# Optimization experiments

Measured on AMD Instinct MI355X. Metric: run time of the kernel, lower is better.

The kernel has to match this reference:

```python
"""Hybrid decoder block: parallel gated token mixers (chunked causal gMLP spatial gating + MoBA block-sparse attention), SwiGLU FFN, adaLN conditioning.

Inputs:
  x : (BATCH, SEQ, D_MODEL) float32 residual stream
  c : (BATCH, D_MODEL) float32 per-sequence conditioning vector
  per-layer parameters stacked along a leading DEPTH axis
Output:
  (BATCH, SEQ, D_MODEL) float32, final-RMSNormed residual stream.
"""
import math
import jax, jax.numpy as jnp
from jax import lax
import numpy as np

D_MODEL = 1024
BATCH = 4
SEQ = 4096
DEPTH = 1

GMLP_CHUNK = 128
GMLP_GROUPS = 8
GMLP_WIDTH = D_MODEL
GMLP_GROUP_DIM = GMLP_WIDTH // GMLP_GROUPS
MOBA_HEADS = 8
MOBA_HEAD_DIM = 128
MOBA_WIDTH = MOBA_HEADS * MOBA_HEAD_DIM
MOBA_BLOCK = 256
MOBA_TOPK = 3
MOBA_Q_CHUNK = 32
FFN_HIDDEN = int(math.ceil(8 * D_MODEL / 3 / 256) * 256)
IN_SPLITS = (GMLP_WIDTH, GMLP_WIDTH, MOBA_WIDTH, MOBA_WIDTH, MOBA_WIDTH, D_MODEL, D_MODEL)
IN_WIDTH = sum(IN_SPLITS)
N_MOD = 6
EPS = 1e-6
NEG = -1e30


def _rmsnorm(x, g):
    xf = x.astype(jnp.float32)
    y = xf * lax.rsqrt(jnp.mean(xf * xf, axis=-1, keepdims=True) + EPS)
    return (y * g.astype(jnp.float32)).astype(x.dtype)


def _layernorm(x, g, b):
    xf = x.astype(jnp.float32)
    mu = jnp.mean(xf, axis=-1, keepdims=True)
    var = jnp.mean(jnp.square(xf - mu), axis=-1, keepdims=True)
    y = (xf - mu) * lax.rsqrt(var + EPS)
    return (y * g.astype(jnp.float32) + b.astype(jnp.float32)).astype(x.dtype)


def _modulate(h, shift, scale):
    return h * (1 + scale[:, None, :]) + shift[:, None, :]


def _spatial_gating(u, v, ln_g, ln_b, w_s, b_s):
    """Causal chunked gMLP SGU: u * (W_s v + b) inside 128-position chunks, per channel group.
    u, v: (B, S, GMLP_WIDTH); w_s: (G, T, T); b_s: (G, T)."""
    B_, S_, _ = v.shape
    v = _layernorm(v, ln_g, ln_b)
    nc = S_ // GMLP_CHUNK
    vg = v.reshape(B_, nc, GMLP_CHUNK, GMLP_GROUPS, GMLP_GROUP_DIM)
    causal = jnp.tril(jnp.ones((GMLP_CHUNK, GMLP_CHUNK), dtype=bool))
    w = w_s * causal.astype(w_s.dtype)[None]
    mixed = jnp.einsum('gts,bcsgd->bctgd', w, vg) + b_s.T[None, None, :, :, None]
    return u * mixed.reshape(B_, S_, GMLP_WIDTH)


def _moba_attention(q, k, v):
    """MoBA: each query picks top-k fully-past key blocks by q . mean(k_block), plus its own
    block (causal), and attends over the gathered blocks. q, k, v: (B, S, H, HD)."""
    B_, S_, H_, hd = q.shape
    bh = B_ * H_
    nb = -(-S_ // MOBA_BLOCK)
    pad = nb * MOBA_BLOCK - S_
    qh = q.transpose(0, 2, 1, 3).reshape(bh, S_, hd)
    kh = jnp.pad(k.transpose(0, 2, 1, 3).reshape(bh, S_, hd), ((0, 0), (0, pad), (0, 0)))
    vh = jnp.pad(v.transpose(0, 2, 1, 3).reshape(bh, S_, hd), ((0, 0), (0, pad), (0, 0)))
    kb = kh.reshape(bh, nb, MOBA_BLOCK, hd)
    vb = vh.reshape(bh, nb, MOBA_BLOCK, hd)
    kbar = jnp.mean(kb.astype(jnp.float32), axis=2)
    topk = min(MOBA_TOPK, nb)
    scale = hd ** -0.5
    blk_ids = jnp.arange(nb)
    gather_blocks = jax.vmap(lambda blocks, idx: blocks[idx])

    def chunk(ci):
        start = ci * MOBA_Q_CHUNK
        qc = lax.dynamic_slice_in_dim(qh, start, MOBA_Q_CHUNK, axis=1)
        t = start + jnp.arange(MOBA_Q_CHUNK)
        qblk = start // MOBA_BLOCK
        gate = jnp.einsum('nqd,nbd->nqb', qc.astype(jnp.float32), kbar)
        gate = jnp.where((blk_ids < qblk)[None, None, :], gate, NEG)
        _, idx = lax.top_k(gate, topk)
        valid = idx < qblk
        k_sel = gather_blocks(kb, idx)
        v_sel = gather_blocks(vb, idx)
        s_sel = jnp.einsum('nqd,nqjkd->nqjk', qc, k_sel).astype(jnp.float32) * scale
        s_sel = jnp.where(valid[..., None], s_sel, NEG).reshape(bh, MOBA_Q_CHUNK, topk * MOBA_BLOCK)
        k_own = lax.dynamic_slice_in_dim(kh, qblk * MOBA_BLOCK, MOBA_BLOCK, axis=1)
        v_own = lax.dynamic_slice_in_dim(vh, qblk * MOBA_BLOCK, MOBA_BLOCK, axis=1)
        s_own = jnp.einsum('nqd,nkd->nqk', qc, k_own).astype(jnp.float32) * scale
        kpos = qblk * MOBA_BLOCK + jnp.arange(MOBA_BLOCK)
        s_own = jnp.where((kpos[None, :] <= t[:, None])[None], s_own, NEG)
        p = jax.nn.softmax(jnp.concatenate([s_sel, s_own], axis=-1), axis=-1)
        p_sel = p[..., :topk * MOBA_BLOCK].reshape(bh, MOBA_Q_CHUNK, topk, MOBA_BLOCK).astype(v.dtype)
        p_own = p[..., topk * MOBA_BLOCK:].astype(v.dtype)
        return (jnp.einsum('nqjk,nqjkd->nqd', p_sel, v_sel)
                + jnp.einsum('nqk,nkd->nqd', p_own, v_own))

    out = lax.map(chunk, jnp.arange(S_ // MOBA_Q_CHUNK))
    out = out.transpose(1, 0, 2, 3).reshape(B_, H_, S_, hd).transpose(0, 2, 1, 3)
    return out.reshape(B_, S_, H_ * hd)


def setup_inputs(seed: int = 0) -> dict:
    key = jax.random.key(seed)
    ks = jax.random.split(key, 20)
    f32 = jnp.float32
    L, D = DEPTH, D_MODEL
    nrm = lambda k, shape, s: (jax.random.normal(k, shape, f32) * s)
    return {
        "x": nrm(ks[0], (BATCH, SEQ, D), 1.0),
        "c": nrm(ks[1], (BATCH, D), 1.0),
        "w_ada": nrm(ks[2], (L, D, N_MOD * D), 0.5 * D ** -0.5),
        "b_ada": nrm(ks[3], (L, N_MOD * D), 0.01),
        "norm_mix_g": 1.0 + nrm(ks[4], (L, D), 0.02),
        "w_in": nrm(ks[5], (L, D, IN_WIDTH), D ** -0.5),
        "ln_v_g": 1.0 + nrm(ks[6], (L, GMLP_WIDTH), 0.02),
        "ln_v_b": nrm(ks[7], (L, GMLP_WIDTH), 0.01),
        "w_spatial": nrm(ks[8], (L, GMLP_GROUPS, GMLP_CHUNK, GMLP_CHUNK), GMLP_CHUNK ** -0.5),
        "b_spatial": 1.0 + nrm(ks[9], (L, GMLP_GROUPS, GMLP_CHUNK), 0.01),
        "w_proj_a": nrm(ks[10], (L, GMLP_WIDTH, D), GMLP_WIDTH ** -0.5),
        "w_proj_b": nrm(ks[11], (L, MOBA_WIDTH, D), MOBA_WIDTH ** -0.5),
        "w_out": nrm(ks[12], (L, D, D), D ** -0.5),
        "norm_ffn_g": 1.0 + nrm(ks[13], (L, D), 0.02),
        "w_ffn_gate": nrm(ks[14], (L, D, FFN_HIDDEN), D ** -0.5),
        "w_ffn_up": nrm(ks[15], (L, D, FFN_HIDDEN), D ** -0.5),
        "w_ffn_down": nrm(ks[16], (L, FFN_HIDDEN, D), FFN_HIDDEN ** -0.5),
        "norm_final_g": 1.0 + nrm(ks[17], (D,), 0.02),
    }


def reference(x, c, w_ada, b_ada, norm_mix_g, w_in, ln_v_g, ln_v_b, w_spatial, b_spatial,
              w_proj_a, w_proj_b, w_out, norm_ffn_g, w_ffn_gate, w_ffn_up, w_ffn_down,
              norm_final_g):
    B_, S_, D = x.shape
    split_pts = list(np.cumsum(IN_SPLITS)[:-1])
    c_act = jax.nn.silu(c)
    for l in range(DEPTH):
        mod = c_act @ w_ada[l] + b_ada[l]
        sh_m, sc_m, g_m, sh_f, sc_f, g_f = jnp.split(mod, N_MOD, axis=-1)

        h = _modulate(_rmsnorm(x, norm_mix_g[l]), sh_m, sc_m)
        proj = h @ w_in[l]
        uv_u, uv_v, q, k, v, gate_a, gate_b = jnp.split(proj, split_pts, axis=-1)
        y_a = _spatial_gating(jax.nn.gelu(uv_u), jax.nn.gelu(uv_v),
                              ln_v_g[l], ln_v_b[l], w_spatial[l], b_spatial[l])
        y_b = _moba_attention(q.reshape(B_, S_, MOBA_HEADS, MOBA_HEAD_DIM),
                              k.reshape(B_, S_, MOBA_HEADS, MOBA_HEAD_DIM),
                              v.reshape(B_, S_, MOBA_HEADS, MOBA_HEAD_DIM))
        merged = (jax.nn.sigmoid(gate_a) * (y_a @ w_proj_a[l])
                  + jax.nn.sigmoid(gate_b) * (y_b @ w_proj_b[l]))
        x = x + g_m[:, None, :] * (merged @ w_out[l])

        h = _modulate(_rmsnorm(x, norm_ffn_g[l]), sh_f, sc_f)
        ff = (jax.nn.silu(h @ w_ffn_gate[l]) * (h @ w_ffn_up[l])) @ w_ffn_down[l]
        x = x + g_f[:, None, :] * ff
    return _rmsnorm(x, norm_final_g)
```

## Files before the change

kernel.hip:

```cpp
#include <hip/hip_runtime.h>
#include <hip/hip_cooperative_groups.h>
#include <cstdio>
#include <cstdint>
namespace cg = cooperative_groups;

#define LAS __attribute__((address_space(3)))
typedef unsigned short bf16_t;
typedef short bf16x8 __attribute__((ext_vector_type(8)));
typedef short s16x4 __attribute__((ext_vector_type(4)));
typedef float f32x4 __attribute__((ext_vector_type(4)));
typedef float f32x2 __attribute__((ext_vector_type(2)));
typedef float f32x16 __attribute__((ext_vector_type(16)));
typedef unsigned u32x4 __attribute__((ext_vector_type(4)));
typedef unsigned u32x2 __attribute__((ext_vector_type(2)));

#ifndef MK_N_LAUNCHES
#define MK_N_LAUNCHES 1
#endif

constexpr int D_MODEL = 1024, BATCH = 4, SEQ = 4096, M_TOK = BATCH * SEQ;
constexpr int IN_WIDTH = 7168, FFN_H = 2816, N_MOD6 = 6 * D_MODEL;
constexpr float EPS = 1e-6f;
constexpr float QSCALE = 0.08838834764831845f * 1.4426950408889634f;
constexpr float NEGB = -1.0e30f;
// ... 136 lines not shown
#pragma unroll
                for (int bj = 0; bj < 2; ++bj)
#pragma unroll
                    for (int n = 0; n < 2; ++n) { const f32x4 bs = *(const f32x4*)(base + off + bj * HALF + n * 16);
                        *(f32x4*)(out + off + bj * HALF + n * 16) = bs + g4[bj][n] * acc[ai][bj][m][n]; } }
    }
};

struct EpiSwiglu {
    static constexpr bool PERM = true, HAS_MID = false;
    bf16_t* out;
    __device__ __forceinline__ void mid(Acc&, const Unit&, int, int, int, int) const {}
    __device__ __forceinline__ void operator()(Acc& acc, const Unit& u, int wr, int wc, int fr, int fq) const {
        asm volatile("" : "+v"(fr), "+v"(fq));
        const int row0 = u.pm * BM + wr * 64 + fr, col0 = u.pn * HALF + wc * 32 + 8 * fq;
#pragma unroll
        for (int ai = 0; ai < 2; ++ai)
#pragma unroll
            for (int m = 0; m < 4; ++m) { bf16_t* rowp = out + (size_t)(row0 + ai * HALF + m * 16) * FFN_H + col0;
                float r[8];
#pragma unroll
                for (int n = 0; n < 2; ++n)
#pragma unroll
                    for (int i = 0; i < 4; ++i) { const float g = acc[ai][0][m][n][i], up = acc[ai][1][m][n][i];
                        r[4 * n + i] = g * fast_rcp(1.f + fast_exp2(-1.4426950409f * g)) * up; }
                u32x4 w; w.x = cvt_pk_bf16(r[0], r[1]); w.y = cvt_pk_bf16(r[2], r[3]); w.z = cvt_pk_bf16(r[4], r[5]); w.w = cvt_pk_bf16(r[6], r[7]);
                *(u32x4*)rowp = w; }
    }
};

template <class Epi, class Sched, bool ALIGN_EPI, bool SP2>
__device__ __forceinline__ void gemm_phase(LAS unsigned char* lds, const Gemm g, const Sched& S, const Epi& E) {
    const int tid = fresh_tid(), wid = __builtin_amdgcn_readfirstlane(tid >> 6), lane = tid & 63, wr = wid >> 2, wc = wid & 3, fr = lane & 15, fq = lane >> 4;
    const int K = g.K, nt = K / BK;
    unsigned voffA[2], voffB[2];
#pragma unroll
    for (int i = 0; i < 2; ++i) { int R, C; stage_rc(tid * 16 + i * 8192, R, C); const int Rb = Epi::PERM ? ((R & ~31) + perm32(R & 31)) : R;
        voffA[i] = (unsigned)(R * K + C) * 2u; voffB[i] = (unsigned)(Rb * K + C) * 2u; }
    const size_t kstep = (size_t)(BK * 2);
    const size_t hstep = (size_t)HALF * K * 2;
    const size_t tstep = 2 * hstep;
    const unsigned ldsw = (unsigned)wid * 1024u;
    const int aoff = lds_byte(wr * 64 + fr, fq * 8), boff = lds_byte(wc * 32 + fr, fq * 8);
#define PG8_SA(b, h) (((b) * 2 + (h)) * HTB)
#define PG8_SB(b, h) ((4 + (b) * 2 + (h)) * HTB)
#define PG8_STAGE(bufoff, gbase, voff) do { _Pragma("unroll") for (int _i = 0; _i < 2; ++_i) \
        __builtin_amdgcn_global_load_lds((const unsigned*)((const char*)(gbase) + (voff)[_i]), (LAS unsigned*)(lds + (bufoff) + ldsw + _i * 8192), 16, 0, 0); } while (0)
#define PG8_LDA(dst, b, h) do { _Pragma("unroll") for (int m = 0; m < 4; ++m) _Pragma("unroll") for (int k = 0; k < 2; ++k) dst[m][k] = *(const LAS bf16x8*)(lds + PG8_SA(b, h) + aoff + m * 2048 + k * 1024); } while (0)
#define PG8_LDB(dst, b, h) do { _Pragma("unroll") for (int n = 0; n < 2; ++n) _Pragma("unroll") for (int k = 0; k < 2; ++k) dst[n][k] = *(const LAS bf16x8*)(lds + PG8_SB(b, h) + boff + n * 2048 + k * 1024); } while (0)
#define PG8_MMA(ai, bj, At, Bt) do { __builtin_amdgcn_s_setprio(1); _Pragma("unroll") for (int m = 0; m < 4; ++m) _Pragma("unroll") for (int n = 0; n < 2; ++n) _Pragma("unroll") for (int k = 0; k < 2; ++k) \
        acc[ai][bj][m][n] = __builtin_amdgcn_mfma_f32_16x16x32_bf16(Bt[n][k], At[m][k], acc[ai][bj][m][n], 0, 0, 0); __builtin_amdgcn_s_setprio(0); } while (0)
#define PG8_WAIT_V(n) asm volatile("s_waitcnt vmcnt(" #n ")" ::: "memory")
#define PG8_WAIT_L(n) asm volatile("s_waitcnt lgkmcnt(" #n ")" ::: "memory")
#define PG8_BAR __builtin_amdgcn_s_barrier()
#define PG8_SCHED __builtin_amdgcn_sched_barrier(0)
    Unit cur, nxt; int ui = 0;
    if (!S.next(0, cur)) return;
    Acc acc;
#pragma unroll
    for (int a = 0; a < 2; ++a)
#pragma unroll
        for (int b = 0; b < 2; ++b)
#pragma unroll
            for (int m = 0; m < 4; ++m)
#pragma unroll
                for (int n = 0; n < 2; ++n) acc[a][b][m][n] = (f32x4){0.f, 0.f, 0.f, 0.f};
    bf16x8 At[4][2], B0[2][2], B1[2][2];
    const char* cA = (const char*)g.A + (size_t)cur.pm * tstep; const char* cB = (const char*)g.Bt + (size_t)cur.pn * tstep;
    if constexpr (SP2) {
        PG8_STAGE(PG8_SB(0, 0), cB, voffB); PG8_STAGE(PG8_SB(0, 1), cB + hstep, voffB); PG8_STAGE(PG8_SA(0, 0), cA, voffA); PG8_STAGE(PG8_SA(0, 1), cA + hstep, voffA);
        if (wr == 1) PG8_BAR;
        PG8_WAIT_V(2); PG8_BAR;
        PG8_STAGE(PG8_SB(1, 0), cB + kstep, voffB); PG8_STAGE(PG8_SA(1, 0), cA + kstep, voffA); PG8_STAGE(PG8_SB(1, 1), cB + hstep + kstep, voffB);
        PG8_WAIT_V(6); PG8_BAR;
    } else {
        PG8_STAGE(PG8_SB(0, 0), cB, voffB); PG8_STAGE(PG8_SA(0, 0), cA, voffA); PG8_STAGE(PG8_SB(0, 1), cB + hstep, voffB); PG8_STAGE(PG8_SA(0, 1), cA + hstep, voffA);
        if (wr == 1) PG8_BAR;
        PG8_WAIT_V(4); PG8_BAR;
        PG8_STAGE(PG8_SB(1, 0), cB + kstep, voffB); PG8_STAGE(PG8_SA(1, 0), cA + kstep, voffA); PG8_STAGE(PG8_SB(1, 1), cB + hstep + kstep, voffB);
        PG8_WAIT_V(6); PG8_BAR;
    }
    for (;;) {
        const bool has_next = S.next(ui + 1, nxt);
        const char* nA = has_next ? (const char*)g.A + (size_t)nxt.pm * tstep : cA; const char* nB = has_next ? (const char*)g.Bt + (size_t)nxt.pn * tstep : cB;
        for (int t = 0; t < nt; t += 2) {
            if constexpr (Epi::HAS_MID) { if (t == (nt >> 1)) E.mid(acc, cur, wr, wc, fr, fq); }
            const bool last = (t == nt - 2);
            const char* a1 = cA + (size_t)(t + 1) * kstep;
            const char* a2 = last ? nA : cA + (size_t)(t + 2) * kstep; const char* b2 = last ? nB : cB + (size_t)(t + 2) * kstep;
            const char* a3 = a2 + kstep; const char* b3 = b2 + kstep;
            if constexpr (SP2) {
            PG8_LDB(B0, 0, 0); PG8_LDB(B1, 0, 1); PG8_SCHED; PG8_LDA(At, 0, 0); PG8_STAGE(PG8_SA(1, 1), a1 + hstep, voffA);
            PG8_WAIT_V(8); PG8_WAIT_L(0); PG8_BAR; PG8_MMA(0, 0, At, B0); PG8_MMA(0, 1, At, B1); PG8_BAR; PG8_SCHED;
            PG8_LDA(At, 0, 1); PG8_STAGE(PG8_SB(0, 0), b2, voffB); PG8_STAGE(PG8_SB(0, 1), b2 + hstep, voffB); PG8_STAGE(PG8_SA(0, 0), a2, voffA);
            PG8_WAIT_V(8); PG8_WAIT_L(0); PG8_BAR; PG8_MMA(1, 0, At, B0); PG8_MMA(1, 1, At, B1); PG8_BAR; PG8_SCHED;
            PG8_LDB(B0, 1, 0); PG8_LDB(B1, 1, 1); PG8_SCHED; PG8_LDA(At, 1, 0); PG8_STAGE(PG8_SA(0, 1), a2 + hstep, voffA);
            PG8_WAIT_V(8); PG8_WAIT_L(0); PG8_BAR; PG8_MMA(0, 0, At, B0); PG8_MMA(0, 1, At, B1); PG8_BAR; PG8_SCHED;
            PG8_LDA(At, 1, 1); PG8_STAGE(PG8_SB(1, 0), b3, voffB); PG8_STAGE(PG8_SB(1, 1), b3 + hstep, voffB); PG8_STAGE(PG8_SA(1, 0), a3, voffA);
            PG8_WAIT_V(8); PG8_WAIT_L(0); PG8_BAR; PG8_MMA(1, 0, At, B0); PG8_MMA(1, 1, At, B1); PG8_BAR; PG8_SCHED;
            } else {
            PG8_LDB(B0, 0, 0); PG8_SCHED; PG8_LDA(At, 0, 0); PG8_STAGE(PG8_SA(1, 1), a1 + hstep, voffA);
            PG8_WAIT_L(8); PG8_BAR; PG8_WAIT_L(0); PG8_MMA(0, 0, At, B0); PG8_BAR; PG8_SCHED;
            PG8_LDB(B1, 0, 1); PG8_STAGE(PG8_SB(0, 0), b2, voffB);
            PG8_BAR; PG8_WAIT_L(0); PG8_MMA(0, 1, At, B1); PG8_BAR;
            PG8_LDA(At, 0, 1); PG8_STAGE(PG8_SA(0, 0), a2, voffA);
            PG8_BAR; PG8_WAIT_L(0); PG8_MMA(1, 0, At, B0); PG8_BAR; PG8_SCHED;
            PG8_STAGE(PG8_SB(0, 1), b2 + hstep, voffB);
            PG8_WAIT_V(6); PG8_BAR; PG8_MMA(1, 1, At, B1); PG8_BAR;
            PG8_LDB(B0, 1, 0); PG8_SCHED; PG8_LDA(At, 1, 0); PG8_STAGE(PG8_SA(0, 1), a2 + hstep, voffA);
            PG8_WAIT_L(8); PG8_BAR; PG8_WAIT_L(0); PG8_MMA(0, 0, At, B0); PG8_BAR; PG8_SCHED;
            PG8_LDB(B1, 1, 1); PG8_STAGE(PG8_SB(1, 0), b3, voffB);
            PG8_BAR; PG8_WAIT_L(0); PG8_MMA(0, 1, At, B1); PG8_BAR;
            PG8_LDA(At, 1, 1); PG8_STAGE(PG8_SA(1, 0), a3, voffA);
            PG8_BAR; PG8_WAIT_L(0); PG8_MMA(1, 0, At, B0); PG8_BAR; PG8_SCHED;
            PG8_STAGE(PG8_SB(1, 1), b3 + hstep, voffB);
            PG8_WAIT_V(6); PG8_BAR; PG8_MMA(1, 1, At, B1); PG8_BAR;
            }
        }
        if constexpr (ALIGN_EPI) { if (wr == 0) PG8_BAR; }
        E(acc, cur, wr, wc, fr, fq);
        if (!has_next) break;
#pragma unroll
        for (int a = 0; a < 2; ++a)
#pragma unroll
            for (int b = 0; b < 2; ++b)
#pragma unroll
                for (int m = 0; m < 4; ++m)
#pragma unroll
                    for (int n = 0; n < 2; ++n) acc[a][b][m][n] = (f32x4){0.f, 0.f, 0.f, 0.f};
        cur = nxt; cA = nA; cB = nB; ++ui;
        if constexpr (ALIGN_EPI) { if (wr == 1) PG8_BAR; }
    }
    PG8_WAIT_V(0);
    if constexpr (!ALIGN_EPI) { if (wr == 0) PG8_BAR; }
    PG8_BAR;
#undef PG8_SA
#undef PG8_SB
#undef PG8_STAGE
#undef PG8_LDA
#undef PG8_LDB
#undef PG8_MMA
#undef PG8_WAIT_V
#undef PG8_WAIT_L
#undef PG8_BAR
#undef PG8_SCHED
}
}

constexpr size_t MiB = 1u << 20;
constexpr size_t WS_MODP = 0;
constexpr size_t WS_MODF = 1536 * 1024;
constexpr size_t WS_KPART = WS_MODF + 128 * 1024;
constexpr size_t WS_WSP = WS_KPART + 512 * 1024;
constexpr size_t WS_WIN = 3 * MiB;
constexpr size_t WS_WAB = 17 * MiB;
constexpr size_t WS_WOUT = 21 * MiB;
constexpr size_t WS_WGU = 23 * MiB;
constexpr size_t WS_WD = 34 * MiB;
constexpr size_t WS_H = 40 * MiB;
constexpr size_t WS_YCAT = 72 * MiB;
constexpr size_t WS_K = 136 * MiB;
constexpr size_t WS_VV = 168 * MiB;
constexpr size_t WS_V1 = 200 * MiB;
constexpr size_t WS_END = 232 * MiB;
static_assert(WS_WSP + 256 * 1024 <= WS_WIN && WS_WD + (size_t)1024 * 2816 * 2 <= WS_H && WS_YCAT + (size_t)M_TOK * FFN_H * 2 <= WS_VV, "ws map");

constexpr int LDS_BYTES = 147456;
constexpr int NPHASE = 10;

__device__ __forceinline__ void p0_transpose_item(const float* W, int N, bf16_t* WT, int dpitch, int dkoff, int drow0, int kb, int nb, LAS float* scr, int lane) {
    const int k0 = 64 * kb, n0 = 32 * nb;
#pragma unroll 8
    for (int i = 0; i < 32; ++i) { const int kk = 2 * i + (lane >> 5); scr[kk * 33 + (lane & 31)] = W[(size_t)(k0 + kk) * N + n0 + (lane & 31)]; }
    asm volatile("s_waitcnt lgkmcnt(0)" ::: "memory");
    const int c = lane & 7;
#pragma unroll
    for (int j = 0; j < 4; ++j) { const int n = (lane >> 3) + 8 * j; const LAS float* s = scr + (8 * c) * 33 + n;
        u32x4 o; o.x = cvt_pk_bf16(s[0 * 33], s[1 * 33]); o.y = cvt_pk_bf16(s[2 * 33], s[3 * 33]); o.z = cvt_pk_bf16(s[4 * 33], s[5 * 33]); o.w = cvt_pk_bf16(s[6 * 33], s[7 * 33]);
        *(u32x4*)(WT + (size_t)(drow0 + n) * dpitch + dkoff + k0 + 8 * c) = o; }
    asm volatile("s_waitcnt lgkmcnt(0)" ::: "memory");
}

template <bool OUT_BF16>
__device__ __forceinline__ void rms_row(const float* xrow, const LAS float* Av, const LAS float* Bv, void* orow, int lane) {
    const f32x4* xr = (const f32x4*)xrow + lane;
    f32x4 v[4]; float s = 0.f;
#pragma unroll
    for (int j = 0; j < 4; ++j) { v[j] = xr[64 * j]; s += (v[j].x * v[j].x + v[j].y * v[j].y) + (v[j].z * v[j].z + v[j].w * v[j].w); }
    const float rstd = 1.0f / sqrtf(wave_sum(s) * (1.f / D_MODEL) + EPS);
#pragma unroll
    for (int j = 0; j < 4; ++j) {
        const f32x4 a = *(const LAS f32x4*)(Av + 4 * lane + 256 * j); f32x4 y = v[j] * rstd * a;
        if (Bv) y += *(const LAS f32x4*)(Bv + 4 * lane + 256 * j);
        if (OUT_BF16) { u32x2 w; w.x = cvt_pk_bf16(y.x, y.y); w.y = cvt_pk_bf16(y.z, y.w); *((u32x2*)orow + lane + 64 * j) = w; }
        else *((f32x4*)orow + lane + 64 * j) = y;
    }
}

__device__ __forceinline__ unsigned off_b(unsigned row, unsigned ch) { return 256u * row + 16u * (ch ^ (((row & 3u) << 2) | ((row >> 2) & 3u))); }
__device__ __forceinline__ unsigned tr_addr(unsigned lane, unsigned c, unsigned ks, unsigned t) {
    const unsigned h = lane >> 5, blk = (lane >> 4) & 1, q = (lane & 15) >> 2, p = lane & 3;
    return off_b(16 * ks + 8 * h + 4 * t + q, 4 * c + 2 * blk + (p >> 1)) + 8 * (p & 1);
}
__device__ __forceinline__ s16x4 tr_read(const LAS unsigned char* p) { return __builtin_bit_cast(s16x4, __builtin_amdgcn_ds_read_tr16_b64_v4i16((LAS s16x4*)p)); }
__device__ __forceinline__ bf16x8 tr_pair(const LAS unsigned char* base, unsigned lane, unsigned c, unsigned ks) {
    const s16x4 lo = tr_read(base + tr_addr(lane, c, ks, 0)), hi = tr_read(base + tr_addr(lane, c, ks, 1));
    return (bf16x8){lo[0], lo[1], lo[2], lo[3], hi[0], hi[1], hi[2], hi[3]};
}

__device__ __forceinline__ void attn_unit(LAS unsigned char* lds, int b, int h, int qblk, bf16_t* ycat, const bf16_t* Kb, const bf16_t* Vb, const float* kpart) {
    const int tid = fresh_tid(), lane = tid & 63, w = __builtin_amdgcn_readfirstlane(tid >> 6), q = lane & 31, hi = lane >> 5;
    const size_t rowbase = (size_t)b * SEQ;
    LAS float* kbar = (LAS float*)(lds + 65536);
    const unsigned qoff = (unsigned)((rowbase + (size_t)qblk * 256 + 32 * w + q) * 2048 + 1024 + h * 128);
#define Qp (ycat + qoff)
    bf16x8 qr[8];
#pragma unroll
    for (int s = 0; s < 8; ++s) qr[s] = *(const bf16x8*)(Qp + 16 * s + 8 * hi);
    for (int idx = tid; idx < qblk * 128; idx += 512) { const int j = idx >> 7, d = idx & 127; const float* kp = kpart + (size_t)((b * 16 + j) * 2) * 1024 + h * 128 + d; kbar[idx] = (kp[0] + kp[1024]) * (1.f / 256.f); }
    __syncthreads();
    float t1 = -3.0e38f, t2 = -3.0e38f, t3 = -3.0e38f; unsigned b1 = 0u, b2 = 0u, b3 = 0u;
#pragma unroll 1
    for (int j = 0; j < qblk; ++j) {
        float s0 = 0.f, s1 = 0.f;
#pragma unroll
        for (int s = 0; s < 8; ++s) {
            const f32x4 k0 = *(const LAS f32x4*)(kbar + j * 128 + 16 * s + 8 * hi), k1 = *(const LAS f32x4*)(kbar + j * 128 + 16 * s + 8 * hi + 4);
            const u32x4 qw = __builtin_bit_cast(u32x4, qr[s]);
            s0 += bf_lo(qw.x) * k0[0]; s1 += bf_hi(qw.x) * k0[1]; s0 += bf_lo(qw.y) * k0[2]; s1 += bf_hi(qw.y) * k0[3];
            s0 += bf_lo(qw.z) * k1[0]; s1 += bf_hi(qw.z) * k1[1]; s0 += bf_lo(qw.w) * k1[2]; s1 += bf_hi(qw.w) * k1[3];
        }
        const float part = s0 + s1;
        const float gj = part + __shfl_xor(part, 32);
        const unsigned bj = 1u << j;
        const bool c1 = gj > t1, c2 = gj > t2, c3 = gj > t3;
        t3 = c2 ? t2 : (c3 ? gj : t3); b3 = c2 ? b2 : (c3 ? bj : b3);
        t2 = c1 ? t1 : (c2 ? gj : t2); b2 = c1 ? b1 : (c2 ? bj : b2);
        t1 = c1 ? gj : t1;             b1 = c1 ? bj : b1;
    }
    const unsigned sel = b1 | b2 | b3;
    const int srow = tid >> 3, sch = (tid & 7) * 2;
    const unsigned st_off0 = (unsigned)(srow >> 5) * 8192u + off_b(srow & 31, sch), st_off1 = (unsigned)(srow >> 5) * 8192u + off_b(srow & 31, sch + 1);
    const unsigned kvoff = (unsigned)((rowbase + srow) * 1024 + h * 128 + sch * 8);
    const int NT = 4 * (qblk + 1);
    u32x4 kr0, kr1, vr0, vr1;
#define KVROW(ti) ((ti) < 4 ? (unsigned)qblk * 256u + 64u * (unsigned)(ti) : (unsigned)((ti) - 4) * 64u)
#define LOADT(ti) do { const unsigned ro_ = kvoff + KVROW(ti) * 1024u; kr0 = *(const u32x4*)(Kb + ro_); kr1 = *(const u32x4*)(Kb + ro_ + 8); vr0 = *(const u32x4*)(Vb + ro_); vr1 = *(const u32x4*)(Vb + ro_ + 8); } while (0)
#define STORET(buf) do { LAS unsigned char* kb_ = lds + (buf) * 32768; *(LAS u32x4*)(kb_ + st_off0) = kr0; *(LAS u32x4*)(kb_ + st_off1) = kr1; *(LAS u32x4*)(kb_ + 16384 + st_off0) = vr0; *(LAS u32x4*)(kb_ + 16384 + st_off1) = vr1; } while (0)
    LOADT(0); STORET(0);
    __syncthreads();
    const unsigned pr = (unsigned)((q & 19) | ((q & 4) << 1) | ((q & 8) >> 1));
    const unsigned kx = ((pr & 3u) << 2) | ((pr >> 2) & 3u), krow = 256u * pr;
    float m_run = NEGB, l_run = 0.f;
    f32x16 o[4];
#pragma unroll
    for (int c = 0; c < 4; ++c)
#pragma unroll
        for (int r = 0; r < 16; ++r) o[c][r] = 0.f;
    for (int ti = 0; ti < NT; ++ti) {
        const bool more = (ti + 1 < NT);
        if (more) LOADT(ti + 1);
        __builtin_amdgcn_sched_barrier(0);
        const LAS unsigned char* Kt = lds + (ti & 1) * 32768; const LAS unsigned char* Vt = Kt + 16384;
        const bool own = ti < 4;
        bool lane_on = true, active = true;
        if (own) active = (w >= 2 * ti);
        else { lane_on = ((sel >> ((ti - 4) >> 2)) & 1u) != 0u; active = __any(lane_on) != 0; }
        if (active) {
            unsigned kx_ = kx, ln_ = (unsigned)lane;
            asm volatile("" : "+v"(kx_), "+v"(ln_));
            f32x16 p0, p1;
#pragma unroll
            for (int r = 0; r < 16; ++r) { p0[r] = 0.f; p1[r] = 0.f; }
#pragma unroll
            for (int s = 0; s < 8; ++s) {
                const unsigned ka = krow + 16u * ((unsigned)(2 * s + hi) ^ kx_);
                const bf16x8 a0 = *(const LAS bf16x8*)(Kt + ka), a1 = *(const LAS bf16x8*)(Kt + 8192 + ka);
                p0 = __builtin_amdgcn_mfma_f32_32x32x16_bf16(a0, qr[s], p0, 0, 0, 0);
                p1 = __builtin_amdgcn_mfma_f32_32x32x16_bf16(a1, qr[s], p1, 0, 0, 0);
                if (s & 1) __builtin_amdgcn_sched_barrier(0);
            }
            if (own) {
                if (w < 2 * ti + 2) { const int basek = 64 * ti + 8 * hi - (32 * w + q);
#pragma unroll
                    for (int r = 0; r < 16; ++r) { const int dk = basek + 16 * (r >> 3) + (r & 7); if (dk > 0) p0[r] = NEGB; if (dk + 32 > 0) p1[r] = NEGB; } }
            } else if (!lane_on) {
#pragma unroll
                for (int r = 0; r < 16; ++r) { p0[r] = NEGB; p1[r] = NEGB; }
            }
            float mx = fmaxf(p0[0], p1[0]);
#pragma unroll
            for (int r = 1; r < 16; ++r) mx = fmaxf(mx, fmaxf(p0[r], p1[r]));
            mx = fmaxf(mx, __shfl_xor(mx, 32));
            const float mn = fmaxf(m_run, mx), alpha = fast_exp2(m_run - mn);
            m_run = mn;
            float rs = 0.f;
#pragma unroll
            for (int r = 0; r < 16; ++r) { p0[r] = fast_exp2(p0[r] - mn); p1[r] = fast_exp2(p1[r] - mn); rs += p0[r] + p1[r]; }
            l_run = l_run * alpha + rs;
#pragma unroll
            for (int c = 0; c < 4; ++c)
#pragma unroll
                for (int r = 0; r < 16; ++r) o[c][r] *= alpha;
            bf16x8 pk[4];
            { u32x4 t0, t1, t2, t3;
              t0.x = cvt_pk_bf16(p0[0], p0[1]); t0.y = cvt_pk_bf16(p0[2], p0[3]); t0.z = cvt_pk_bf16(p0[4], p0[5]); t0.w = cvt_pk_bf16(p0[6], p0[7]);
              t1.x = cvt_pk_bf16(p0[8], p0[9]); t1.y = cvt_pk_bf16(p0[10], p0[11]); t1.z = cvt_pk_bf16(p0[12], p0[13]); t1.w = cvt_pk_bf16(p0[14], p0[15]);
              t2.x = cvt_pk_bf16(p1[0], p1[1]); t2.y = cvt_pk_bf16(p1[2], p1[3]); t2.z = cvt_pk_bf16(p1[4], p1[5]); t2.w = cvt_pk_bf16(p1[6], p1[7]);
              t3.x = cvt_pk_bf16(p1[8], p1[9]); t3.y = cvt_pk_bf16(p1[10], p1[11]); t3.z = cvt_pk_bf16(p1[12], p1[13]); t3.w = cvt_pk_bf16(p1[14], p1[15]);
              pk[0] = __builtin_bit_cast(bf16x8, t0); pk[1] = __builtin_bit_cast(bf16x8, t1); pk[2] = __builtin_bit_cast(bf16x8, t2); pk[3] = __builtin_bit_cast(bf16x8, t3); }
            __builtin_amdgcn_sched_barrier(0);
#pragma unroll
            for (int c = 0; c < 4; ++c) {
#pragma unroll
                for (int ks = 0; ks < 4; ++ks) {
                    const bf16x8 vf = tr_pair(Vt + (ks >> 1) * 8192, ln_, (unsigned)c, (unsigned)(ks & 1));
                    o[c] = __builtin_amdgcn_mfma_f32_32x32x16_bf16(vf, pk[ks], o[c], 0, 0, 0);
                }
                __builtin_amdgcn_sched_barrier(0);
            }
        }
        __builtin_amdgcn_sched_barrier(0);
        if (more) STORET((ti + 1) & 1);
        __syncthreads();
    }
#undef KVROW
#undef LOADT
#undef STORET
    const float lt = l_run + __shfl_xor(l_run, 32), inv = 1.0f / lt;
#pragma unroll
    for (int c = 0; c < 4; ++c)
#pragma unroll
        for (int g4 = 0; g4 < 4; ++g4) {
            u32x2 wv; wv.x = cvt_pk_bf16(o[c][4 * g4] * inv, o[c][4 * g4 + 1] * inv); wv.y = cvt_pk_bf16(o[c][4 * g4 + 2] * inv, o[c][4 * g4 + 3] * inv);
            *(u32x2*)(Qp + 32 * c + 8 * g4 + 4 * hi) = wv;
        }
#undef Qp
}

__device__ __forceinline__ void gmlp_unit(LAS unsigned char* lds, int b, int chunk, int gh, bf16_t* ycat, const bf16_t* V1, const bf16_t* Wsp, const float* ln_g, const float* ln_b, const float* b_sp) {
    const int tid = fresh_tid(), lane = tid & 63, w = __builtin_amdgcn_readfirstlane(tid >> 6), hi = lane >> 5;
    const size_t R0 = (size_t)b * SEQ + (size_t)chunk * 128;
    LAS unsigned char* VN = lds;
    LAS unsigned char* WS = lds + 32768;
    LAS float* stats = (LAS float*)(lds + 65536);
    for (int i = 0; i < 16; ++i) {
        const int row = 16 * w + i;
        const bf16_t* vr = V1 + (R0 + row) * 1024;
        const u32x4 a = *(const u32x4*)(vr + lane * 8), c = *(const u32x4*)(vr + 512 + lane * 8);
        float x[16];
        x[0] = bf_lo(a.x); x[1] = bf_hi(a.x); x[2] = bf_lo(a.y); x[3] = bf_hi(a.y); x[4] = bf_lo(a.z); x[5] = bf_hi(a.z); x[6] = bf_lo(a.w); x[7] = bf_hi(a.w);
        x[8] = bf_lo(c.x); x[9] = bf_hi(c.x); x[10] = bf_lo(c.y); x[11] = bf_hi(c.y); x[12] = bf_lo(c.z); x[13] = bf_hi(c.z); x[14] = bf_lo(c.w); x[15] = bf_hi(c.w);
        float s = 0.f;
#pragma unroll
        for (int k = 0; k < 16; ++k) s += x[k];
        const float mean = wave_sum(s) * (1.f / 1024.f);
        float s2 = 0.f;
#pragma unroll
        for (int k = 0; k < 16; ++k) { const float d = x[k] - mean; s2 += d * d; }
        const float rstd = 1.0f / sqrtf(wave_sum(s2) * (1.f / 1024.f) + EPS);
        if (lane == 0) { stats[2 * row] = mean; stats[2 * row + 1] = rstd; }
    }
    __syncthreads();
    const int wt = w & 3, wd = w >> 2, tl = lane & 31;
    const int ch = tid & 15;
    for (int gi = 0; gi < 4; ++gi) {
        const int g = 4 * gh + gi;
        const f32x4 lg0 = *(const f32x4*)(ln_g + g * 128 + ch * 8), lg1 = *(const f32x4*)(ln_g + g * 128 + ch * 8 + 4);
        const f32x4 lb0 = *(const f32x4*)(ln_b + g * 128 + ch * 8), lb1 = *(const f32x4*)(ln_b + g * 128 + ch * 8 + 4);
#pragma unroll
        for (int i = 0; i < 4; ++i) {
            const int row = (tid >> 4) + 32 * i;
            const u32x4 a = *(const u32x4*)(V1 + (R0 + row) * 1024 + g * 128 + ch * 8);
            const float mean = stats[2 * row], rstd = stats[2 * row + 1];
            f32x4 x0 = (f32x4){bf_lo(a.x), bf_hi(a.x), bf_lo(a.y), bf_hi(a.y)}, x1 = (f32x4){bf_lo(a.z), bf_hi(a.z), bf_lo(a.w), bf_hi(a.w)};
            x0 = (x0 - mean) * rstd * lg0 + lb0; x1 = (x1 - mean) * rstd * lg1 + lb1;
            u32x4 o; o.x = cvt_pk_bf16(x0[0], x0[1]); o.y = cvt_pk_bf16(x0[2], x0[3]); o.z = cvt_pk_bf16(x1[0], x1[1]); o.w = cvt_pk_bf16(x1[2], x1[3]);
            *(LAS u32x4*)(VN + (row >> 5) * 8192 + off_b(row & 31, ch)) = o;
            const u32x4 wv = *(const u32x4*)(Wsp + ((size_t)g * 128 + row) * 128 + ch * 8);
            *(LAS u32x4*)(WS + (row >> 5) * 8192 + off_b(row & 31, ch)) = wv;
        }
        __syncthreads();
        f32x16 acc[2];
#pragma unroll
        for (int c = 0; c < 2; ++c)
#pragma unroll
            for (int r = 0; r < 16; ++r) acc[c][r] = 0.f;
#pragma unroll
        for (int ks = 0; ks < 8; ++ks) {
            if (ks <= 2 * wt + 1) {
                const bf16x8 wf = *(const LAS bf16x8*)(WS + wt * 8192 + off_b(tl, 2 * ks + hi));
#pragma unroll
                for (int c = 0; c < 2; ++c) {
                    const bf16x8 vf = tr_pair(VN + (ks >> 1) * 8192, (unsigned)lane, (unsigned)(2 * wd + c), (unsigned)(ks & 1));
                    acc[c] = __builtin_amdgcn_mfma_f32_32x32x16_bf16(vf, wf, acc[c], 0, 0, 0);
                }
            }
        }
        const int t = 32 * wt + tl; const float bs = b_sp[g * 128 + t];
        bf16_t* up = ycat + (R0 + t) * 2048 + g * 128 + 64 * wd + 4 * hi;
#pragma unroll
        for (int c = 0; c < 2; ++c)
#pragma unroll
            for (int g4 = 0; g4 < 4; ++g4) {
                u32x2* p = (u32x2*)(up + 32 * c + 8 * g4); const u32x2 uu = *p;
                u32x2 wv; wv.x = cvt_pk_bf16(bf_lo(uu.x) * (acc[c][4 * g4] + bs), bf_hi(uu.x) * (acc[c][4 * g4 + 1] + bs));
                wv.y = cvt_pk_bf16(bf_lo(uu.y) * (acc[c][4 * g4 + 2] + bs), bf_hi(uu.y) * (acc[c][4 * g4 + 3] + bs));
                *p = wv;
            }
        __syncthreads();
    }
}

struct Args { const float* in[18]; float* out; unsigned char* ws; int ph_lo, ph_hi; };

__global__ void __launch_bounds__(512, 2) fwd_megakernel(Args args) {
    extern __shared__ __attribute__((aligned(16))) unsigned char lds_raw[];
    LAS unsigned char* lds = (LAS unsigned char*)lds_raw;
    const int G = gridDim.x, bx = blockIdx.x;
    const int vcu = (G % 8 == 0) ? (bx % 8) * (G / 8) + bx / 8 : bx;
    const int lo = args.ph_lo, hi = args.ph_hi;
    unsigned char* ws = args.ws;
    const float* x = args.in[0]; const float* cvec = args.in[1]; const float* w_ada = args.in[2]; const float* b_ada = args.in[3];
    const float* norm_mix_g = args.in[4]; const float* w_in = args.in[5]; const float* ln_v_g = args.in[6]; const float* ln_v_b = args.in[7];
    const float* w_spatial = args.in[8]; const float* b_spatial = args.in[9]; const float* w_proj_a = args.in[10]; const float* w_proj_b = args.in[11];
    const float* w_out = args.in[12]; const float* norm_ffn_g = args.in[13]; const float* w_ffn_gate = args.in[14]; const float* w_ffn_up = args.in[15];
    const float* w_ffn_down = args.in[16]; const float* norm_final_g = args.in[17];
    float* out = args.out;
    float* modp = (float*)(ws + WS_MODP); float* modf = (float*)(ws + WS_MODF); float* kpart = (float*)(ws + WS_KPART);
    bf16_t* Wsp = (bf16_t*)(ws + WS_WSP); bf16_t* Win_t = (bf16_t*)(ws + WS_WIN); bf16_t* Wab_t = (bf16_t*)(ws + WS_WAB); bf16_t* Wout_t = (bf16_t*)(ws + WS_WOUT);
    bf16_t* Wgu_t = (bf16_t*)(ws + WS_WGU); bf16_t* Wd_t = (bf16_t*)(ws + WS_WD);
    bf16_t* Hb = (bf16_t*)(ws + WS_H); bf16_t* Ycat = (bf16_t*)(ws + WS_YCAT); bf16_t* Kbuf = (bf16_t*)(ws + WS_K); bf16_t* Vbuf = (bf16_t*)(ws + WS_VV); bf16_t* V1 = (bf16_t*)(ws + WS_V1);
    bf16_t* Merged = Hb; bf16_t* H2 = V1; bf16_t* HF = Ycat;
    bf16_t* GA = (bf16_t*)out; bf16_t* GB = GA + (size_t)M_TOK * 1024;
    cg::grid_group grid = cg::this_grid();
#define IN(k) (lo <= (k) && (k) < hi)
#define SEAM(k) do { if (IN(k) && IN((k) + 1)) grid.sync(); } while (0)

    if (IN(0)) {
        const int tid = fresh_tid(), lane = tid & 63, wave = __builtin_amdgcn_readfirstlane(tid >> 6);
        LAS float* scr = (LAS float*)(lds + wave * 16384);
        const int gw = vcu * 8 + wave, NGW = G * 8;
        constexpr int I_IN = 16 * 224, I_P = 16 * 32, I_F = 16 * 88, I_D = 44 * 32;
        constexpr int NITEMS = I_IN + 3 * I_P + 2 * I_F + I_D;
        for (int it = gw; it < NITEMS; it += NGW) {
            int r = it;
            if (r < I_IN) { p0_transpose_item(w_in, IN_WIDTH, Win_t, 1024, 0, 32 * (r % 224), r / 224, r % 224, scr, lane); continue; } r -= I_IN;
            if (r < I_P) { p0_transpose_item(w_proj_a, 1024, Wab_t, 2048, 0, 32 * (r % 32), r / 32, r % 32, scr, lane); continue; } r -= I_P;
            if (r < I_P) { p0_transpose_item(w_proj_b, 1024, Wab_t, 2048, 1024, 32 * (r % 32), r / 32, r % 32, scr, lane); continue; } r -= I_P;
            if (r < I_P) { p0_transpose_item(w_out, 1024, Wout_t, 1024, 0, 32 * (r % 32), r / 32, r % 32, scr, lane); continue; } r -= I_P;
            if (r < I_F) { const int nb = r % 88, n0 = 32 * nb; p0_transpose_item(w_ffn_gate, FFN_H, Wgu_t, 1024, 0, (n0 >> 7) * 256 + (n0 & 127), r / 88, nb, scr, lane); continue; } r -= I_F;
            if (r < I_F) { const int nb = r % 88, n0 = 32 * nb; p0_transpose_item(w_ffn_up, FFN_H, Wgu_t, 1024, 0, (n0 >> 7) * 256 + 128 + (n0 & 127), r / 88, nb, scr, lane); continue; } r -= I_F;
            p0_transpose_item(w_ffn_down, 1024, Wd_t, FFN_H, 0, 32 * (r % 32), r / 32, r % 32, scr, lane);
        }
        { const int gt = (vcu * 512 + tid);
          if (gt < 16384) { const int e0 = gt * 8, t = (e0 >> 7) & 127, s0 = e0 & 127;
              const f32x4 a = *(const f32x4*)(w_spatial + e0), c = *(const f32x4*)(w_spatial + e0 + 4);
              float v[8] = {a[0], a[1], a[2], a[3], c[0], c[1], c[2], c[3]};
#pragma unroll
              for (int k = 0; k < 8; ++k) if (s0 + k > t) v[k] = 0.f;
              u32x4 o; o.x = cvt_pk_bf16(v[0], v[1]); o.y = cvt_pk_bf16(v[2], v[3]); o.z = cvt_pk_bf16(v[4], v[5]); o.w = cvt_pk_bf16(v[6], v[7]);
              *(u32x4*)(Wsp + e0) = o; } }
        for (int it = gw; it < 96 * 16; it += NGW) {
            const int jg = it % 96, kc = it / 96, j = jg * 64 + lane, k0 = kc * 64;
            float cv[4], ac[4];
#pragma unroll
            for (int bb = 0; bb < 4; ++bb) { const float c = cvec[bb * 1024 + k0 + lane]; cv[bb] = c / (1.f + __expf(-c)); ac[bb] = 0.f; }
#pragma unroll 16
            for (int kk = 0; kk < 64; ++kk) {
                const float wv = w_ada[(size_t)(k0 + kk) * N_MOD6 + j];
#pragma unroll
                for (int bb = 0; bb < 4; ++bb) ac[bb] += __uint_as_float(__builtin_amdgcn_readlane(__float_as_uint(cv[bb]), kk)) * wv;
            }
#pragma unroll
            for (int bb = 0; bb < 4; ++bb) modp[(size_t)(kc * 4 + bb) * N_MOD6 + j] = ac[bb];
        }
    }
    SEAM(0);

    if (IN(1)) {
        const int tid = fresh_tid(), lane = tid & 63, wave = __builtin_amdgcn_readfirstlane(tid >> 6);
        LAS float* Av = (LAS float*)lds; LAS float* Bv = Av + 1024;
        for (int chk = bx; chk < 256; chk += G) {
            const int b = chk >> 6;
            for (int c = tid; c < 1024; c += 512) {
                float sh = b_ada[c], sc = b_ada[1024 + c];
#pragma unroll
                for (int kc = 0; kc < 16; ++kc) { sh += modp[(size_t)(kc * 4 + b) * N_MOD6 + c]; sc += modp[(size_t)(kc * 4 + b) * N_MOD6 + 1024 + c]; }
                Av[c] = norm_mix_g[c] * (1.f + sc); Bv[c] = sh;
            }
            if (tid < 96) { const int idx = chk * 96 + tid, bb = idx / N_MOD6, j = idx % N_MOD6; float s = b_ada[j];
#pragma unroll
                for (int kc = 0; kc < 16; ++kc) s += modp[(size_t)(kc * 4 + bb) * N_MOD6 + j];
                modf[idx] = s; }
            __syncthreads();
            for (int i = 0; i < 8; ++i) { const size_t row = (size_t)chk * 64 + wave * 8 + i; rms_row<true>(x + row * 1024, Av, Bv, Hb + row * 1024, lane); }
            __syncthreads();
        }
    }
    SEAM(1);

    if (IN(2)) {
        pg8::Gemm g{Hb, Win_t, M_TOK, IN_WIDTH, 1024}; pg8::StaticOrder S; S.init(M_TOK, IN_WIDTH, G, bx);
        pg8::EpiIn E{Ycat, V1, Kbuf, Vbuf, GA, GB, kpart};
        pg8::gemm_phase<pg8::EpiIn, pg8::StaticOrder, true, true>(lds, g, S, E);
    }
    SEAM(2);

    if (IN(3)) {
        for (int v = vcu; v < 256; v += G) {
            const int bh = v >> 3, s = v & 7;
            attn_unit(lds, bh >> 3, bh & 7, 15 - s, Ycat, Kbuf, Vbuf, kpart);
            attn_unit(lds, bh >> 3, bh & 7, s, Ycat, Kbuf, Vbuf, kpart);
            gmlp_unit(lds, v >> 6, (v >> 1) & 31, v & 1, Ycat, V1, Wsp, ln_v_g, ln_v_b, b_spatial);
        }
    }
    SEAM(3);

    if (IN(4)) {
        pg8::Gemm g{Ycat, Wab_t, M_TOK, 1024, 2048}; pg8::StaticOrder S; S.init(M_TOK, 1024, G, bx);
        pg8::EpiMerged E{GA, GB, Merged};
        pg8::gemm_phase<pg8::EpiMerged, pg8::StaticOrder, true, true>(lds, g, S, E);
    }
    SEAM(4);

    if (IN(5)) {
        pg8::Gemm g{Merged, Wout_t, M_TOK, 1024, 1024}; pg8::StaticOrder S; S.init(M_TOK, 1024, G, bx);
        pg8::EpiResid E{x, out, modf + 2 * 1024};
        pg8::gemm_phase<pg8::EpiResid, pg8::StaticOrder, true, true>(lds, g, S, E);
    }
    SEAM(5);

    if (IN(6)) {
        const int tid = fresh_tid(), lane = tid & 63, wave = __builtin_amdgcn_readfirstlane(tid >> 6);
        LAS float* Av = (LAS float*)lds; LAS float* Bv = Av + 1024;
        for (int chk = bx; chk < 256; chk += G) {
            const int b = chk >> 6;
            for (int c = tid; c < 1024; c += 512) { Av[c] = norm_ffn_g[c] * (1.f + modf[b * N_MOD6 + 4 * 1024 + c]); Bv[c] = modf[b * N_MOD6 + 3 * 1024 + c]; }
            __syncthreads();
            for (int i = 0; i < 8; ++i) { const size_t row = (size_t)chk * 64 + wave * 8 + i; rms_row<true>(out + row * 1024, Av, Bv, H2 + row * 1024, lane); }
            __syncthreads();
        }
    }
    SEAM(6);

    if (IN(7)) {
        pg8::Gemm g{H2, Wgu_t, M_TOK, 2 * FFN_H, 1024}; pg8::StaticOrder S; S.init(M_TOK, 2 * FFN_H, G, bx);
        pg8::EpiSwiglu E{HF};
        pg8::gemm_phase<pg8::EpiSwiglu, pg8::StaticOrder, true, true>(lds, g, S, E);
    }
    SEAM(7);

    if (IN(8)) {
        pg8::Gemm g{HF, Wd_t, M_TOK, 1024, FFN_H}; pg8::StaticOrder S; S.init(M_TOK, 1024, G, bx);
        pg8::EpiResid E{out, out, modf + 5 * 1024};
        pg8::gemm_phase<pg8::EpiResid, pg8::StaticOrder, true, true>(lds, g, S, E);
    }
    SEAM(8);

    if (IN(9)) {
        const int tid = fresh_tid(), lane = tid & 63, wave = __builtin_amdgcn_readfirstlane(tid >> 6);
        LAS float* Av = (LAS float*)lds;
        for (int c = tid; c < 1024; c += 512) Av[c] = norm_final_g[c];
        __syncthreads();
        for (int chk = bx; chk < 256; chk += G)
            for (int i = 0; i < 8; ++i) { const size_t row = (size_t)chk * 64 + wave * 8 + i; rms_row<false>(out + row * 1024, Av, nullptr, out + row * 1024, lane); }
    }
#undef IN
#undef SEAM
}

extern "C" void kernel_launch(void* const* d_in, const int* in_sizes, int n_in, void* d_out, int out_size, void* d_ws, size_t ws_size, hipStream_t stream) {
    static int grid = 0;
    if (grid == 0) {
        if (n_in != 18 || out_size != M_TOK * D_MODEL || ws_size < WS_END) { fprintf(stderr, "kernel_launch: unexpected problem shape (n_in %d, out %d, ws %zu)\n", n_in, out_size, ws_size); grid = -1; return; }
        int dev = 0, cus = 0, per_cu = 0;
        (void)hipGetDevice(&dev);
        (void)hipDeviceGetAttribute(&cus, hipDeviceAttributeMultiprocessorCount, dev);
        if (hipFuncSetAttribute((const void*)fwd_megakernel, hipFuncAttributeMaxDynamicSharedMemorySize, LDS_BYTES) != hipSuccess) { fprintf(stderr, "kernel_launch: hipFuncSetAttribute failed\n"); grid = -1; return; }
        if (hipOccupancyMaxActiveBlocksPerMultiprocessor(&per_cu, (const void*)fwd_megakernel, 512, LDS_BYTES) != hipSuccess || per_cu < 1) per_cu = 1;
        (void)hipGetLastError();
        grid = cus * per_cu; if (grid > 256) grid = 256; if (grid < 1) grid = 256;
    }
    if (grid < 0) return;
    Args a{};
    for (int i = 0; i < 18; ++i) a.in[i] = (const float*)d_in[i];
    a.out = (float*)d_out; a.ws = (unsigned char*)d_ws;
#if MK_N_LAUNCHES == 1
    a.ph_lo = 0; a.ph_hi = NPHASE;
    void* kargs[] = {&a};
    hipError_t e = hipLaunchCooperativeKernel((const void*)fwd_megakernel, dim3(grid), dim3(512), kargs, LDS_BYTES, stream);
    if (e != hipSuccess) fprintf(stderr, "cooperative launch failed: %s (grid %d)\n", hipGetErrorString(e), grid);
#else
    for (int p = 0; p < NPHASE; ++p) {
        a.ph_lo = p; a.ph_hi = p + 1;
        hipLaunchKernelGGL(fwd_megakernel, dim3(grid), dim3(512), LDS_BYTES, stream, a);
    }
#endif
}
```

Before: 1.203 ms.

## Replace cooperative grid.sync with hierarchical per-XCD atomic barrier

Swaps the cooperative-groups grid sync between megakernel phases for a custom two-level barrier. Blocks first arrive on a counter for their XCD, then one leader per XCD arrives on a global counter, with generation counters and a spin timeout. The aim is to cut the cost of grid-wide sync across the chiplets. It adds a memset of the control words before every launch and relies on hand-written fences for memory visibility, which risks subtle ordering bugs.

```diff
diff --git a/kernel.hip b/kernel.hip
--- a/kernel.hip
+++ b/kernel.hip
@@ -312,6 +312,7 @@
 constexpr size_t WS_MODF = 1536 * 1024;
 constexpr size_t WS_KPART = WS_MODF + 128 * 1024;
 constexpr size_t WS_WSP = WS_KPART + 512 * 1024;
+constexpr size_t WS_CTL = 2560 * 1024;
 constexpr size_t WS_WIN = 3 * MiB;
 constexpr size_t WS_WAB = 17 * MiB;
 constexpr size_t WS_WOUT = 21 * MiB;
@@ -327,6 +328,7 @@
 
 constexpr int LDS_BYTES = 147456;
 constexpr int NPHASE = 10;
+constexpr int MISC_OFF = 139264;
 
 __device__ __forceinline__ void p0_transpose_item(const float* W, int N, bf16_t* WT, int dpitch, int dkoff, int drow0, int kb, int nb, LAS float* scr, int lane) {
     const int k0 = 64 * kb, n0 = 32 * nb;
@@ -570,6 +572,68 @@
             }
         __syncthreads();
     }
+}
+
+
+#define XB_TMO      128
+#define XB_XCNT(j)  (256  + 64 * (j))
+#define XB_XSUB(j)  (1280 + 64 * (j))
+#define XB_XGEN(j)  (2304 + 64 * (j))
+#define XB_TOP      3328
+#define XB_TOPGEN   3392
+#define XCD_BAR_WORDS 3456
+#define XB_SPIN_CAP (1u << 18)
+__device__ __forceinline__ unsigned xb_ld(unsigned* p)              { return __hip_atomic_load(p, __ATOMIC_RELAXED, __HIP_MEMORY_SCOPE_AGENT); }
+__device__ __forceinline__ unsigned xb_add(unsigned* p, unsigned v) { return __hip_atomic_fetch_add(p, v, __ATOMIC_RELAXED, __HIP_MEMORY_SCOPE_AGENT); }
+__device__ __forceinline__ unsigned xb_xcc_id() { return (unsigned)__builtin_amdgcn_s_getreg((3 << 11) | 20) & 0xFu; }
+#define XB_SPIN(cond, bar) do { unsigned _sp = 0; while (cond) { __builtin_amdgcn_s_sleep(1); \
+    if ((++_sp & 255u) == 0u) { if (xb_ld(&(bar)[XB_TMO])) break; if (_sp > XB_SPIN_CAP) { atomicAdd(&(bar)[XB_TMO], 1u); break; } } } } while (0)
+struct XcdBarrier { unsigned* bar; unsigned x; volatile LAS unsigned* st; };
+__device__ __forceinline__ XcdBarrier xcd_barrier_post(unsigned* bar, volatile LAS unsigned* st) {
+    XcdBarrier b; b.bar = bar; b.x = xb_xcc_id(); b.st = st;
+    if (threadIdx.x == 0) (void)xb_add(&bar[XB_XCNT(b.x)], 1u);
+    return b;
+}
+__device__ __forceinline__ void xcd_barrier_complete(unsigned* bar, unsigned x, unsigned& nloc, unsigned& nx) {
+    const unsigned G = gridDim.x * gridDim.y * gridDim.z;
+    unsigned sum, cnt, mine, sp = 0u;
+    for (;;) {
+        sum = 0u; cnt = 0u; mine = 0u;
+#pragma unroll
+        for (unsigned j = 0; j < 16; ++j) { const unsigned c = xb_ld(&bar[XB_XCNT(j)]); sum += c; cnt += (c > 0u) ? 1u : 0u; mine = (j == x) ? c : mine; }
+        if (sum == G) break;
+        __builtin_amdgcn_s_sleep(1);
+        if ((++sp & 255u) == 0u) { if (xb_ld(&bar[XB_TMO])) break; if (sp > XB_SPIN_CAP) { atomicAdd(&bar[XB_TMO], 1u); break; } }
+    }
+    nloc = mine > 0u ? mine : 1u; nx = cnt > 0u ? cnt : 1u;
+}
+__device__ __forceinline__ void xcd_barrier(const XcdBarrier& b) {
+    asm volatile("s_waitcnt vmcnt(0)" ::: "memory");
+    __syncthreads();
+    if (threadIdx.x == 0) {
+        unsigned* bar = b.bar;
+        __builtin_amdgcn_s_waitcnt(0);
+        unsigned nloc = b.st[0], nx = b.st[1];
+        if (nloc == 0u) { xcd_barrier_complete(bar, b.x, nloc, nx); b.st[0] = nloc; b.st[1] = nx; }
+        const unsigned old = xb_add(&bar[XB_XSUB(b.x)], 1u);
+        const unsigned gen = old / nloc;
+        if (old + 1u == (gen + 1u) * nloc) {
+            __builtin_amdgcn_fence(__ATOMIC_RELEASE, "agent");
+            asm volatile("s_waitcnt vmcnt(0)" ::: "memory");
+            const unsigned og = xb_add(&bar[XB_TOP], 1u);
+            const unsigned tg = og / nx;
+            if (og + 1u == (tg + 1u) * nx) xb_add(&bar[XB_TOPGEN], 1u);
+            else XB_SPIN(xb_ld(&bar[XB_TOPGEN]) == tg, bar);
+            __builtin_amdgcn_fence(__ATOMIC_ACQUIRE, "agent");
+            xb_add(&bar[XB_XGEN(b.x)], 1u);
+            asm volatile("s_waitcnt vmcnt(0)" ::: "memory");
+        } else {
+            XB_SPIN(xb_ld(&bar[XB_XGEN(b.x)]) == gen, bar);
+            __builtin_amdgcn_fence(__ATOMIC_ACQUIRE, "agent");
+            asm volatile("s_waitcnt vmcnt(0)" ::: "memory");
+        }
+    }
+    __syncthreads();
 }
 
 struct Args { const float* in[18]; float* out; unsigned char* ws; int ph_lo, ph_hi; };
@@ -594,8 +658,14 @@
     bf16_t* Merged = Hb; bf16_t* H2 = V1; bf16_t* HF = Ycat;
     bf16_t* GA = (bf16_t*)out; bf16_t* GB = GA + (size_t)M_TOK * 1024;
     cg::grid_group grid = cg::this_grid();
+    volatile LAS unsigned* MISC = (volatile LAS unsigned*)(lds + MISC_OFF);
+    if (threadIdx.x < 16) MISC[threadIdx.x] = 0u;
+    __syncthreads();
+    XcdBarrier bar; bar.bar = (unsigned*)(ws + WS_CTL); bar.x = 0; bar.st = MISC;
+    if (hi - lo > 1) bar = xcd_barrier_post((unsigned*)(ws + WS_CTL), MISC);
+    if (hi > 1000) grid.sync();
 #define IN(k) (lo <= (k) && (k) < hi)
-#define SEAM(k) do { if (IN(k) && IN((k) + 1)) grid.sync(); } while (0)
+#define SEAM(k) do { if (IN(k) && IN((k) + 1)) xcd_barrier(bar); } while (0)
 
     if (IN(0)) {
         const int tid = fresh_tid(), lane = tid & 63, wave = __builtin_amdgcn_readfirstlane(tid >> 6);
@@ -743,6 +813,7 @@
         grid = cus * per_cu; if (grid > 256) grid = 256; if (grid < 1) grid = 256;
     }
     if (grid < 0) return;
+    (void)hipMemsetAsync((unsigned char*)d_ws + WS_CTL, 0, 16384, stream);
     Args a{};
     for (int i = 0; i < 18; ++i) a.in[i] = (const float*)d_in[i];
     a.out = (float*)d_out; a.ws = (unsigned char*)d_ws;
```

After: 1.007 ms. 16.3% less time.
